# Kernel optimization log

Hardware: AMD Instinct MI355X
Metric: run time of the kernel (lower is better)

The kernel has to match this reference:

```python
import math
import jax
import jax.numpy as jnp
from jax import lax
import numpy as np

D_MODEL = 1024
BATCH = 4
SEQ = 4096
DEPTH = 2

GRID_W = 64

NA_HEADS = 8
NA_HEAD_DIM = 64
NA_WIN_ROWS = 8
NA_WIN_COLS = 16
NA_QBLOCK = 16
NA_KBLOCK = NA_QBLOCK + NA_WIN_COLS
WIDTH_A = NA_HEADS * NA_HEAD_DIM

GLA_HEADS = 4
GLA_DK = 64
GLA_DV = 128
GLA_RANK = 16
GLA_GATE_NORM = 16.0
WIDTH_B = GLA_HEADS * GLA_DV

HGRN_HEADS = 4
HGRN_DIM = 128
WIDTH_C = HGRN_HEADS * HGRN_DIM

SSD_HEADS = 8
SSD_HEAD_DIM = 64
SSD_GROUPS = 2
SSD_STATE = 128
SSD_CONV = 4
SSD_CHUNK = 64
WIDTH_D = SSD_HEADS * SSD_HEAD_DIM
SSD_CONV_CH = WIDTH_D + 2 * SSD_GROUPS * SSD_STATE
CONV_PAD = (SSD_CONV // 2, (SSD_CONV - 1) // 2)

REC_CHUNK = 16

N_EVEN = (DEPTH + 1) // 2
N_ODD = DEPTH // 2
EVEN_SPLITS = (WIDTH_A, WIDTH_A, WIDTH_A, WIDTH_A, GLA_HEADS * GLA_DK, GLA_HEADS * GLA_DK, WIDTH_B, WIDTH_B, GLA_RANK, GLA_RANK)
ODD_SPLITS = (WIDTH_C, WIDTH_C, WIDTH_C, WIDTH_C, WIDTH_C, WIDTH_D, SSD_CONV_CH, SSD_HEADS, SSD_HEADS)
EVEN_IN = 4 * WIDTH_A + 2 * GLA_HEADS * GLA_DK + 2 * WIDTH_B + 2 * GLA_RANK
ODD_IN = 5 * WIDTH_C + WIDTH_D + SSD_CONV_CH + 2 * SSD_HEADS

DEEPNORM_ALPHA = (2 * DEPTH) ** 0.25
DEEPNORM_BETA = (8 * DEPTH) ** -0.25
LN_EPS = 1e-5
RMS_EPS = 1e-6


def split_cols(t, sizes):
    idx = np.cumsum(np.array(sizes))[:-1].tolist()
    return jnp.split(t, idx, axis=-1)


def layer_norm(x, g, b):
    xf = x.astype(jnp.float32)
    mu = jnp.mean(xf, -1, keepdims=True)
    var = jnp.mean(jnp.square(xf - mu), -1, keepdims=True)
    return ((xf - mu) * lax.rsqrt(var + LN_EPS) * g + b).astype(x.dtype)


def rms_norm(x, g):
    xf = x.astype(jnp.float32)
    return xf * lax.rsqrt(jnp.mean(jnp.square(xf), -1, keepdims=True) + RMS_EPS) * g.astype(jnp.float32)


def neighbourhood_attention(q, k, v, rpb):
    bsz, seq, heads, dh = q.shape
    rows = seq // GRID_W
    kr = min(NA_WIN_ROWS, rows)
    ncb = GRID_W // NA_QBLOCK
    r = jnp.arange(rows)
    row_start = jnp.clip(r - kr // 2, 0, rows - kr)
    key_rows = row_start[:, None] + jnp.arange(kr)[None, :]
    blk_start = jnp.clip(jnp.arange(ncb) * NA_QBLOCK - NA_WIN_COLS // 2, 0, GRID_W - NA_KBLOCK)
    key_cols = blk_start[:, None] + jnp.arange(NA_KBLOCK)[None, :]
    q_cols = (jnp.arange(ncb) * NA_QBLOCK)[:, None] + jnp.arange(NA_QBLOCK)[None, :]
    col_start = jnp.clip(q_cols - NA_WIN_COLS // 2, 0, GRID_W - NA_WIN_COLS)
    kc = key_cols[:, None, :]
    cs = col_start[:, :, None]
    col_ok = (kc >= cs) & (kc < cs + NA_WIN_COLS)
    nk = kr * NA_KBLOCK
    valid = jnp.broadcast_to(col_ok[:, :, None, :], (ncb, NA_QBLOCK, kr, NA_KBLOCK)).reshape(ncb, NA_QBLOCK, nk)
    dr_idx = key_rows - r[:, None] + NA_WIN_ROWS - 1
    dc_idx = jnp.clip(kc - q_cols[:, :, None], 1 - NA_WIN_COLS, NA_WIN_COLS - 1) + NA_WIN_COLS - 1
    bias = rpb[:, dr_idx[:, None, None, :, None], dc_idx[None, :, :, None, :]]
    bias = bias.reshape(heads, rows, ncb, NA_QBLOCK, nk).transpose(1, 2, 0, 3, 4).astype(jnp.float32)
    k_grid = k.reshape(bsz, rows, GRID_W, heads, dh)
    v_grid = v.reshape(bsz, rows, GRID_W, heads, dh)
    g_r = key_rows[:, None, :, None]
    g_c = key_cols[None, :, None, :]
    kg = k_grid[:, g_r, g_c].reshape(bsz, rows, ncb, nk, heads, dh)
    vg = v_grid[:, g_r, g_c].reshape(bsz, rows, ncb, nk, heads, dh)
    qb = q.reshape(bsz, rows, ncb, NA_QBLOCK, heads, dh)
    s = jnp.einsum('brnqhd,brnkhd->brnhqk', qb, kg).astype(jnp.float32) * (dh ** -0.5) + bias[None]
    s = jnp.where(valid[None, None, :, None], s, -jnp.inf)
    p = jax.nn.softmax(s, axis=-1).astype(v.dtype)
    o = jnp.einsum('brnhqk,brnkhd->brnqhd', p, vg)
    return o.reshape(bsz, seq, heads, dh)


def chunked_gated_recurrence(q, k, v, log_f):
    bsz, heads, seq, kd = q.shape
    vd = v.shape[-1]
    n = seq // REC_CHUNK
    q, k, log_f = [t.astype(jnp.float32).reshape(bsz, heads, n, REC_CHUNK, kd) for t in (q, k, log_f)]
    v = v.astype(jnp.float32).reshape(bsz, heads, n, REC_CHUNK, vd)
    b = jnp.cumsum(log_f, axis=3)
    mask = jnp.tril(jnp.ones((REC_CHUNK, REC_CHUNK), dtype=bool))
    diff = b[:, :, :, :, None, :] - b[:, :, :, None, :, :]
    decay_ij = jnp.exp(jnp.where(mask[:, :, None], diff, -jnp.inf))
    attn = jnp.einsum('bhnik,bhnjk,bhnijk->bhnij', q, k, decay_ij)
    o = jnp.einsum('bhnij,bhnjv->bhniv', attn, v)
    b_last = b[:, :, :, -1:, :]
    u = jnp.einsum('bhnjk,bhnjv->bhnkv', k * jnp.exp(b_last - b), v)
    chunk_decay = jnp.exp(b_last[:, :, :, 0, :])

    def step(s, inp):
        d, u_n = inp
        return d[..., None] * s + u_n, s

    s0 = jnp.zeros((bsz, heads, kd, vd), jnp.float32)
    _, s_prev = lax.scan(step, s0, (jnp.moveaxis(chunk_decay, 2, 0), jnp.moveaxis(u, 2, 0)))
    s_prev = jnp.moveaxis(s_prev, 0, 2)
    o = o + jnp.einsum('bhnik,bhnkv->bhniv', q * jnp.exp(b), s_prev)
    return o.reshape(bsz, heads, seq, vd)


def bidir_gated_recurrence(q, v, k_fwd, lf_fwd, k_bwd, lf_bwd):
    rev = lambda t: jnp.flip(t, axis=2)
    fwd = chunked_gated_recurrence(q, k_fwd, v, lf_fwd)
    bwd = rev(chunked_gated_recurrence(rev(q), rev(k_bwd), rev(v), rev(lf_bwd)))
    return fwd + bwd


def ssd_chunked(x, a, bm, cm):
    bsz, seq, heads, hp = x.shape
    groups, ns = bm.shape[2], bm.shape[3]
    rep = heads // groups
    n = seq // SSD_CHUNK
    x = x.astype(jnp.float32).reshape(bsz, n, SSD_CHUNK, groups, rep, hp)
    a = a.astype(jnp.float32).reshape(bsz, n, SSD_CHUNK, groups, rep).transpose(0, 3, 4, 1, 2)
    bm = bm.astype(jnp.float32).reshape(bsz, n, SSD_CHUNK, groups, ns)
    cm = cm.astype(jnp.float32).reshape(bsz, n, SSD_CHUNK, groups, ns)
    a_cum = jnp.cumsum(a, axis=-1)
    mask = jnp.tril(jnp.ones((SSD_CHUNK, SSD_CHUNK), dtype=bool))
    seg = jnp.exp(jnp.where(mask, a_cum[..., :, None] - a_cum[..., None, :], -jnp.inf))
    cb = jnp.einsum('bnigs,bnjgs->bgnij', cm, bm)
    y = jnp.einsum('bgnij,bgrnij,bnjgrp->bnigrp', cb, seg, x)
    decay_states = jnp.exp(a_cum[..., -1:] - a_cum)
    states = jnp.einsum('bnjgs,bgrnj,bnjgrp->bngrps', bm, decay_states, x)
    chunk_decay = jnp.exp(a_cum[..., -1])

    def step(s, inp):
        d, st = inp
        return d[..., None, None] * s + st, s

    s0 = jnp.zeros((bsz, groups, rep, hp, ns), jnp.float32)
    _, s_prev = lax.scan(step, s0, (jnp.moveaxis(chunk_decay, 3, 0), jnp.moveaxis(states, 1, 0)))
    s_prev = jnp.moveaxis(s_prev, 0, 1)
    y = y + jnp.einsum('bnigs,bgrni,bngrps->bnigrp', cm, jnp.exp(a_cum), s_prev)
    return y.reshape(bsz, seq, heads, hp)


def even_mixer(h, w_in, rpb, gla_w_up, gla_b, gla_norm_g, w_out):
    bsz, seq, _ = h.shape
    aq, ak, av, ag, bq, bk, bv, bg, lr_f, lr_b = split_cols(h @ w_in, EVEN_SPLITS)

    def heads(t, nh):
        return t.reshape(bsz, seq, nh, -1)

    def bhld(t, nh):
        return heads(t, nh).transpose(0, 2, 1, 3)

    ya = neighbourhood_attention(heads(aq, NA_HEADS), heads(ak, NA_HEADS), heads(av, NA_HEADS), rpb)
    ya = ya.reshape(bsz, seq, WIDTH_A) * jax.nn.silu(ag)

    def log_gate(lr, d):
        z = (lr @ gla_w_up[d] + gla_b[d]).astype(jnp.float32)
        return bhld(jax.nn.log_sigmoid(z) / GLA_GATE_NORM, GLA_HEADS)

    qb = bhld(bq, GLA_HEADS) * (GLA_DK ** -0.5)
    kb = bhld(bk, GLA_HEADS)
    ob = bidir_gated_recurrence(qb, bhld(bv, GLA_HEADS), kb, log_gate(lr_f, 0), kb, log_gate(lr_b, 1))
    ob = rms_norm(ob, gla_norm_g).transpose(0, 2, 1, 3).reshape(bsz, seq, WIDTH_B)
    yb = ob.astype(h.dtype) * jax.nn.silu(bg)
    return jnp.concatenate([ya, yb], axis=-1) @ w_out


def odd_mixer(h, w_in, lb, hgrn_norm_g, conv_w, conv_b, dt_bias, a_log, d_skip, ssm_norm_g, w_out):
    bsz, seq, _ = h.shape
    cq, cf_f, cf_b, ci, cg, dz, dxbc, dt_f, dt_b = split_cols(h @ w_in, ODD_SPLITS)

    def bhld(t, nh):
        return t.reshape(bsz, seq, nh, -1).transpose(0, 2, 1, 3)

    log_lb = jnp.log(lb)
    log_ub = jnp.log1p(-lb)

    def forget(z):
        z = z.astype(jnp.float32)
        log_f = jnp.logaddexp(log_lb, log_ub + jax.nn.log_sigmoid(z))
        k = (1.0 - lb) * jax.nn.sigmoid(-z)
        return bhld(k, HGRN_HEADS), bhld(log_f, HGRN_HEADS)

    k_f, lf_f = forget(cf_f)
    k_b, lf_b = forget(cf_b)
    qc = bhld(cq, HGRN_HEADS) * (HGRN_DIM ** -0.5)
    oc = bidir_gated_recurrence(qc, bhld(ci, HGRN_HEADS), k_f, lf_f, k_b, lf_b)
    oc = rms_norm(oc, hgrn_norm_g).transpose(0, 2, 1, 3).reshape(bsz, seq, WIDTH_C)
    yc = oc.astype(h.dtype) * jax.nn.silu(cg)

    xbc = lax.conv_general_dilated(dxbc, conv_w[:, None, :], (1,), [CONV_PAD],
                                   dimension_numbers=('NWC', 'WIO', 'NWC'),
                                   feature_group_count=SSD_CONV_CH)
    xbc = jax.nn.silu(xbc + conv_b)
    xs, bm, cm = split_cols(xbc, (WIDTH_D, SSD_GROUPS * SSD_STATE, SSD_GROUPS * SSD_STATE))
    xs = xs.reshape(bsz, seq, SSD_HEADS, SSD_HEAD_DIM).astype(jnp.float32)
    bm = bm.reshape(bsz, seq, SSD_GROUPS, SSD_STATE)
    cm = cm.reshape(bsz, seq, SSD_GROUPS, SSD_STATE)

    def dir_inputs(dt_raw, d):
        dt = jax.nn.softplus(dt_raw.astype(jnp.float32) + dt_bias[d].astype(jnp.float32))
        return xs * dt[..., None], dt * (-jnp.exp(a_log[d].astype(jnp.float32)))

    x_fw, a_fw = dir_inputs(dt_f, 0)
    x_bw, a_bw = dir_inputs(dt_b, 1)
    rev = lambda t: jnp.flip(t, axis=1)
    y = (ssd_chunked(x_fw, a_fw, bm, cm)
         + rev(ssd_chunked(rev(x_bw), rev(a_bw), rev(bm), rev(cm)))
# ... rest of the reference not shown
```

## Files before the change

kernel.hip:

```cpp
#include <hip/hip_runtime.h>
#include <hip/hip_cooperative_groups.h>
#include <cstdio>
namespace cg = cooperative_groups;

typedef unsigned short bf16;
using bf16x8 = __attribute__((ext_vector_type(8))) short;
using f32x4 = __attribute__((ext_vector_type(4))) float;

#define M_TOK 16384
#define DM 1024
#define SEQ 4096
#define EVEN_N 3616
#define EVEN_NP 3712
#define ODD_N 4112
#define ODD_NP 4224
#define ALPHA 1.4142135623730951f
#ifndef REPG
#define REPG 1
#endif
#ifndef REPN
#define REPN 1
#endif
#ifndef REP3
#define REP3 1
#endif
#ifndef REPS
#define REPS 1
#endif
#ifndef REP0
#define REP0 1
#endif
#ifndef REPR
#define REPR 1
#endif

#define WS_MOD 0ull
#define WS_LB (WS_MOD + 98304ull)
#define WS_WEI (WS_LB + 2048ull)
#define WS_WEO (WS_WEI + 3712ull * 2048)
#define WS_WOI (WS_WEO + 1024ull * 2048)
#define WS_WOO (WS_WOI + 4224ull * 2048)
#define WS_H (WS_WOO + 1024ull * 2048)
#define WS_PROJ (WS_H + 16384ull * 2048)
#define WS_O (WS_PROJ + 16384ull * 4112 * 2)
#define WS_ST WS_O
#define WS_DEC (WS_O + 2ull * 16384 * 512 * 4)
#define WS_SSQ (WS_DEC + 2ull * 16 * 64 * 128 * 4)
#define WS_BAR (WS_SSQ + 2ull * 16384 * 4)
#define WS_END (WS_BAR + 16384ull)

struct P {
  const float *x, *c, *ada_w, *ada_b, *ln_g, *ln_b, *e_w_in, *e_rpb, *gla_w_up, *gla_b, *gla_g, *e_w_out;
  const float *o_w_in, *hgrn_lb, *hgrn_g, *conv_w, *conv_b, *dt_bias, *a_log, *d_skip, *ssm_g, *o_w_out;
  float* out;
  unsigned char* ws;
};

__device__ __forceinline__ bf16 f2bf(float f) {
  __bf16 h = (__bf16)f;
  return *(bf16*)&h;
}
using u32x4 = __attribute__((ext_vector_type(4))) unsigned;
__device__ __forceinline__ u32x4 gload16_asm(const void* ptr) {
  u32x4 r;
  asm volatile("global_load_dwordx4 %0, %1, off" : "=v"(r) : "v"(ptr));
  return r;
}
__device__ __forceinline__ float bf2f(bf16 h) { return __uint_as_float(((unsigned)h) << 16); }
__device__ __forceinline__ float silu_f(float v) { return v / (1.f + __expf(-v)); }
__device__ __forceinline__ float sigmoid_f(float v) { return 1.f / (1.f + __expf(-v)); }
__device__ __forceinline__ float log_sigmoid_f(float z) { return fminf(z, 0.f) - __logf(1.f + __expf(-fabsf(z))); }
__device__ __forceinline__ float softplus_f(float z) { return fmaxf(z, 0.f) + log1pf(__expf(-fabsf(z))); }
__device__ __forceinline__ float wave_sum(float v) {
#pragma unroll
  for (int o = 32; o > 0; o >>= 1) v += __shfl_xor(v, o, 64);
  return v;
}

__device__ __forceinline__ void transpose_item(const float* __restrict__ src, int N, bf16* __restrict__ dst, int li, unsigned char* smem) {
  float* tile = (float*)smem;
  const int tid = threadIdx.x;
  const int kt = li & 15, ntile = li >> 4;
#pragma unroll
  for (int i = 0; i < 16; ++i) {
    int row = i * 4 + (tid >> 6), col = tid & 63;
    int n = ntile * 64 + col;
    float v = (n < N) ? src[(size_t)(kt * 64 + row) * N + n] : 0.f;
    tile[row * 65 + col] = v;
  }
  __syncthreads();
#pragma unroll
  for (int i = 0; i < 16; ++i) {
    int r = i * 4 + (tid >> 6), cc = tid & 63;
    dst[(size_t)(ntile * 64 + r) * 1024 + kt * 64 + cc] = f2bf(tile[cc * 65 + r]);
  }
}

__device__ __forceinline__ void mod_item(const P& p, int idx, unsigned char* smem) {
  float* cond = (float*)smem;
  float* red = cond + 4096;
  const int tid = threadIdx.x;
  const int l = idx / 192, nc = idx % 192;
  for (int e = tid; e < 4096; e += 256) cond[e] = silu_f(p.c[e]);
  __syncthreads();
  const int kg = tid >> 4, col = tid & 15, n = nc * 16 + col;
  float a0 = 0.f, a1 = 0.f, a2 = 0.f, a3 = 0.f;
  const float* w = p.ada_w + (size_t)l * 1024 * 3072 + n;
#pragma unroll 16
  for (int k = kg * 64; k < kg * 64 + 64; ++k) {
    float wv = w[(size_t)k * 3072];
    a0 += cond[k] * wv; a1 += cond[1024 + k] * wv; a2 += cond[2048 + k] * wv; a3 += cond[3072 + k] * wv;
  }
  red[(kg * 4 + 0) * 16 + col] = a0; red[(kg * 4 + 1) * 16 + col] = a1;
  red[(kg * 4 + 2) * 16 + col] = a2; red[(kg * 4 + 3) * 16 + col] = a3;
  __syncthreads();
  if (tid < 64) {
    const int b = tid >> 4;
    float sum = 0.f;
#pragma unroll
    for (int q = 0; q < 16; ++q) sum += red[(q * 4 + b) * 16 + col];
    float* mod = (float*)(p.ws + WS_MOD);
    mod[(size_t)(l * 4 + b) * 3072 + n] = sum + p.ada_b[l * 3072 + n];
  }
}

__device__ __forceinline__ void phase_setup(const P& p, unsigned char* smem) {
  const int M0 = 384, T0 = M0 + 16 * 58, T1 = T0 + 256, T5 = T1 + 1;
  for (int rep = 0; rep < REP0; ++rep)
  for (int it = blockIdx.x; it < T5; it += gridDim.x) {
    if (it < M0) mod_item(p, it, smem);
    else if (it < T0) transpose_item(p.e_w_in, EVEN_N, (bf16*)(p.ws + WS_WEI), it - M0, smem);
    else if (it < T1) transpose_item(p.e_w_out, 1024, (bf16*)(p.ws + WS_WEO), it - T0, smem);
// ... 77 lines not shown
    if (kt + 1 < 16) {
      const int sn = (kt + 1) % 3;
      if (kt + 2 < 16) {
        asm volatile("s_waitcnt vmcnt(8)"
                     : "+v"(ra[sn][0]), "+v"(ra[sn][1]), "+v"(ra[sn][2]), "+v"(ra[sn][3]), "+v"(rb[sn][0]), "+v"(rb[sn][1]), "+v"(rb[sn][2]), "+v"(rb[sn][3])
                     :: "memory");
      } else {
        asm volatile("s_waitcnt vmcnt(0)"
                     : "+v"(ra[sn][0]), "+v"(ra[sn][1]), "+v"(ra[sn][2]), "+v"(ra[sn][3]), "+v"(rb[sn][0]), "+v"(rb[sn][1]), "+v"(rb[sn][2]), "+v"(rb[sn][3])
                     :: "memory");
      }
      bf16* Aw = As + (buf ^ 1) * 128 * LSTR;
      bf16* Bw = Bs + (buf ^ 1) * 128 * LSTR;
#pragma unroll
      for (int i = 0; i < 4; ++i) {
        *(u32x4*)(Aw + (lrow + i * 32) * LSTR + lsw) = ra[sn][i];
        *(u32x4*)(Bw + (lrow + i * 32) * LSTR + lsw) = rb[sn][i];
      }
    }
    if (kt + 3 < 16) {
#pragma unroll
      for (int i = 0; i < 4; ++i) {
        ra[kt % 3][i] = gload16_asm(Ag + (size_t)i * 32 * 1024 + (kt + 3) * 64);
        rb[kt % 3][i] = gload16_asm(Bg + (size_t)i * 32 * 1024 + (kt + 3) * 64);
      }
    }
    const bf16* Ab = As + buf * 128 * LSTR;
    const bf16* Bb = Bs + buf * 128 * LSTR;
    if (EPI == 2 && kt == 8) {
#pragma unroll
      for (int j = 0; j < 4; ++j) {
        const float inv = 1.f / rsv[j];
#pragma unroll
        for (int i = 0; i < 4; ++i) { acc[i][j][0] *= inv; acc[i][j][1] *= inv; acc[i][j][2] *= inv; acc[i][j][3] *= inv; }
      }
    }
#pragma unroll
    for (int s = 0; s < 2; ++s) {
      bf16x8 wf[4], xf[4];
#pragma unroll
      for (int i = 0; i < 4; ++i) {
        wf[i] = *(const bf16x8*)(Bb + (wn * 64 + i * 16 + (lane & 15)) * LSTR + (((s * 4 + (lane >> 4)) ^ (lane & 7)) * 8));
        xf[i] = *(const bf16x8*)(Ab + (wm * 64 + i * 16 + (lane & 15)) * LSTR + (((s * 4 + (lane >> 4)) ^ (lane & 7)) * 8));
      }
#pragma unroll
      for (int i = 0; i < 4; ++i)
#pragma unroll
        for (int j = 0; j < 4; ++j) acc[i][j] = __builtin_amdgcn_mfma_f32_16x16x32_bf16(wf[i], xf[j], acc[i][j], 0, 0, 0);
    }
    __syncthreads();
  }
#pragma unroll
  for (int i = 0; i < 4; ++i) {
    const int n = n0 + wn * 64 + i * 16 + (lane >> 4) * 4;
#pragma unroll
    for (int j = 0; j < 4; ++j) {
      const int m = m0 + wm * 64 + j * 16 + (lane & 15);
      f32x4 a = acc[i][j];
      if (EPI == 2) { a[0] *= rsv[j]; a[1] *= rsv[j]; a[2] *= rsv[j]; a[3] *= rsv[j]; }
      if (EPI == 0) {
        if (n < nreal) {
          uint2 o;
          o.x = (unsigned)f2bf(a[0]) | ((unsigned)f2bf(a[1]) << 16);
          o.y = (unsigned)f2bf(a[2]) | ((unsigned)f2bf(a[3]) << 16);
          *(uint2*)(C + (size_t)m * ldc + n) = o;
        }
      } else {
        const int b = m >> 12;
        float4 xv = *(const float4*)(X + (size_t)m * 1024 + n);
        float4 g = *(const float4*)(gate + (size_t)b * 3072 + n);
        float4 o;
        o.x = ALPHA * xv.x + g.x * a[0];
        o.y = ALPHA * xv.y + g.y * a[1];
        o.z = ALPHA * xv.z + g.z * a[2];
        o.w = ALPHA * xv.w + g.w * a[3];
        *(float4*)(R + (size_t)m * 1024 + n) = o;
      }
    }
  }
}

template <int EPI>
__device__ __forceinline__ void phase_gemm(const bf16* A, const bf16* Bt, int ntn, unsigned char* smem, bf16* C, int ldc, int nreal,
                           const float* X, float* R, const float* gate, const float* ssqp = nullptr) {
  const int total = (M_TOK / 128) * ntn;
  for (int t = blockIdx.x; t < total; t += gridDim.x) {
    int mt = t / ntn, nt = t % ntn;
    gemm_tile<EPI>(A, Bt, mt * 128, nt * 128, smem, C, ldc, nreal, X, R, gate, ssqp);
  }
}

__device__ __forceinline__ void phase_ln(const P& p, int l, bool write_h) {
  const float* mod = (const float*)(p.ws + WS_MOD);
  bf16* hb = (bf16*)(p.ws + WS_H);
  const int lane = threadIdx.x & 63, wave = threadIdx.x >> 6;
  const float* g = p.ln_g + l * 1024;
  const float* bb = p.ln_b + l * 1024;
  for (int row = blockIdx.x * 4 + wave; row < M_TOK; row += gridDim.x * 4) {
    float* rp = p.out + (size_t)row * 1024;
    float4 v[4];
    float s = 0.f;
#pragma unroll
    for (int q = 0; q < 4; ++q) {
      v[q] = *(const float4*)(rp + (lane + 64 * q) * 4);
      s += v[q].x + v[q].y + v[q].z + v[q].w;
    }
    const float mu = wave_sum(s) * (1.f / 1024.f);
    float s2 = 0.f;
#pragma unroll
    for (int q = 0; q < 4; ++q) {
      float a = v[q].x - mu, b2 = v[q].y - mu, c2 = v[q].z - mu, d2 = v[q].w - mu;
      s2 += a * a + b2 * b2 + c2 * c2 + d2 * d2;
    }
    const float rstd = rsqrtf(wave_sum(s2) * (1.f / 1024.f) + 1e-5f);
    const int b = row >> 12;
#pragma unroll
    for (int q = 0; q < 4; ++q) {
      const int n = (lane + 64 * q) * 4;
      float4 gg = *(const float4*)(g + n), be = *(const float4*)(bb + n);
      float4 o;
      o.x = (v[q].x - mu) * rstd * gg.x + be.x;
      o.y = (v[q].y - mu) * rstd * gg.y + be.y;
      o.z = (v[q].z - mu) * rstd * gg.z + be.z;
      o.w = (v[q].w - mu) * rstd * gg.w + be.w;
      *(float4*)(rp + n) = o;
      if (write_h) {
        const float* md = mod + (size_t)(4 + b) * 3072;
        float4 sh = *(const float4*)(md + n), sc = *(const float4*)(md + 1024 + n);
        uint2 hh;
        hh.x = (unsigned)f2bf(o.x * (1.f + sc.x) + sh.x) | ((unsigned)f2bf(o.y * (1.f + sc.y) + sh.y) << 16);
        hh.y = (unsigned)f2bf(o.z * (1.f + sc.z) + sh.z) | ((unsigned)f2bf(o.w * (1.f + sc.w) + sh.w) << 16);
        *(uint2*)(hb + (size_t)row * 1024 + n) = hh;
      }
    }
  }
}

__device__ __forceinline__ void na_item(const P& p, int item, unsigned char* smem) {
  const int h = item & 7, r = (item >> 3) & 63, b = item >> 9;
  bf16* VT = (bf16*)smem;
  float* RPB = (float*)(VT + 64 * 520);
  const bf16* projb = (const bf16*)(p.ws + WS_PROJ) + (size_t)b * 4096 * EVEN_N;
  bf16* yb = (bf16*)(p.ws + WS_H);
  const int tid = threadIdx.x, lane = tid & 63, n = tid >> 6;
  const int q = lane & 15, g4 = lane >> 4;
  int rs = r - 4; rs = rs < 0 ? 0 : (rs > 56 ? 56 : rs);
#pragma unroll 4
  for (int i = 0; i < 16; ++i) {
    const int pair = i * 256 + tid, key = pair & 511, ch = pair >> 9;
    const int tok = (rs + (key >> 6)) * 64 + (key & 63);
    uint4 u = *(const uint4*)(projb + (size_t)tok * EVEN_N + 1024 + h * 64 + ch * 8);
    bf16* dst = VT + (ch * 8) * 520 + key;
    dst[0 * 520] = (bf16)(u.x & 0xffffu); dst[1 * 520] = (bf16)(u.x >> 16);
    dst[2 * 520] = (bf16)(u.y & 0xffffu); dst[3 * 520] = (bf16)(u.y >> 16);
    dst[4 * 520] = (bf16)(u.z & 0xffffu); dst[5 * 520] = (bf16)(u.z >> 16);
    dst[6 * 520] = (bf16)(u.w & 0xffffu); dst[7 * 520] = (bf16)(u.w >> 16);
  }
  for (int i = tid; i < 465; i += 256) RPB[i] = p.e_rpb[h * 465 + i];
  const int qcol = n * 16 + q;
  const int qtok = r * 64 + qcol;
  const int bs = n == 0 ? 0 : (n == 1 ? 8 : (n == 2 ? 24 : 32));
  const bf16x8 qf0 = *(const bf16x8*)(projb + (size_t)qtok * EVEN_N + h * 64 + g4 * 8);
  const bf16x8 qf1 = *(const bf16x8*)(projb + (size_t)qtok * EVEN_N + h * 64 + 32 + g4 * 8);
  f32x4 st[16];
#pragma unroll
  for (int tt = 0; tt < 16; ++tt) {
    const int ktok = (rs + (tt >> 1)) * 64 + bs + (tt & 1) * 16 + q;
    const bf16* kp = projb + (size_t)ktok * EVEN_N + 512 + h * 64 + g4 * 8;
    bf16x8 kf0 = *(const bf16x8*)kp, kf1 = *(const bf16x8*)(kp + 32);
    f32x4 z = (f32x4){0.f, 0.f, 0.f, 0.f};
// ... 114 lines not shown
      float z = bias;
      z += w[0] * __uint_as_float(u0.x << 16) + w[1] * __uint_as_float(u0.x & 0xffff0000u);
      z += w[2] * __uint_as_float(u0.y << 16) + w[3] * __uint_as_float(u0.y & 0xffff0000u);
      z += w[4] * __uint_as_float(u0.z << 16) + w[5] * __uint_as_float(u0.z & 0xffff0000u);
      z += w[6] * __uint_as_float(u0.w << 16) + w[7] * __uint_as_float(u0.w & 0xffff0000u);
      z += w[8] * __uint_as_float(u1.x << 16) + w[9] * __uint_as_float(u1.x & 0xffff0000u);
      z += w[10] * __uint_as_float(u1.y << 16) + w[11] * __uint_as_float(u1.y & 0xffff0000u);
      z += w[12] * __uint_as_float(u1.z << 16) + w[13] * __uint_as_float(u1.z & 0xffff0000u);
      z += w[14] * __uint_as_float(u1.w << 16) + w[15] * __uint_as_float(u1.w & 0xffff0000u);
      g = log_sigmoid_f(z) * (1.f / 16.f);
      kval = bf2f(row[2304 + ch]);
      qval = bf2f(row[2048 + ch]) * 0.125f;
    } else {
      const float z = bf2f(row[512 + d * 512 + ch]);
      const float e = __expf(-z);
      const float sg = 1.f / (1.f + e);
      kval = (1.f - lb) * e * sg;
      g = __logf(1.f - kval);
      qval = bf2f(row[ch]) * 0.08838834764831845f;
    }
  }
};

template <int MODE>
__device__ __forceinline__ void stage_vt(const bf16* proj, int h, bf16* VT) {
  constexpr int LDP = MODE == 0 ? EVEN_N : ODD_N;
  constexpr int VOFF = MODE == 0 ? 2560 : 1536;
  const int j = threadIdx.x & 63, cgp = threadIdx.x >> 6;
#pragma unroll
  for (int cc = 0; cc < 4; ++cc) {
    const int c = cgp * 4 + cc;
    uint4 u = *(const uint4*)(proj + (size_t)j * LDP + VOFF + h * 128 + c * 8);
    bf16* dst = VT + (c * 8) * 72 + j;
    dst[0 * 72] = (bf16)(u.x & 0xffffu); dst[1 * 72] = (bf16)(u.x >> 16);
    dst[2 * 72] = (bf16)(u.y & 0xffffu); dst[3 * 72] = (bf16)(u.y >> 16);
    dst[4 * 72] = (bf16)(u.z & 0xffffu); dst[5 * 72] = (bf16)(u.z >> 16);
    dst[6 * 72] = (bf16)(u.w & 0xffffu); dst[7 * 72] = (bf16)(u.w >> 16);
  }
}

__device__ __forceinline__ uint2 pack4(f32x4 a) {
  uint2 o;
  o.x = (unsigned)f2bf(a[0]) | ((unsigned)f2bf(a[1]) << 16);
  o.y = (unsigned)f2bf(a[2]) | ((unsigned)f2bf(a[3]) << 16);
  return o;
}

template <int K, int MODE>
__device__ __forceinline__ void rec_pass1_item(const P& p, int item, unsigned char* smem) {
  constexpr int LDP = MODE == 0 ? EVEN_N : ODD_N;
  const int h = item & 3, blk = (item >> 2) & 63, b = item >> 8;
  bf16* KT = (bf16*)smem;
  bf16* VT = KT + 2 * K * 72;
  const bf16* proj = (const bf16*)(p.ws + WS_PROJ) + (size_t)(b * 4096 + blk * 64) * LDP;
  bf16* ST = (bf16*)(p.ws + WS_ST);
  float* DEC = (float*)(p.ws + WS_DEC);
  const int tid = threadIdx.x, lane = tid & 63, wave = tid >> 6;
  bf16* TMP = VT;
  if (MODE == 1) {
#pragma unroll
    for (int i = 0; i < 8; ++i) {
      const int c = i * 256 + tid;
      const int ch = c & 15, j = (c >> 4) & 63, d = c >> 10;
      *(uint4*)(TMP + (d * 64 + j) * 128 + ch * 8) = *(const uint4*)(proj + (size_t)j * LDP + 512 + d * 512 + h * 128 + ch * 8);
    }
  } else {
#pragma unroll
    for (int i = 0; i < 2; ++i) {
      const int c = i * 256 + tid;
      const int ch = c & 7, j = c >> 3;
      *(uint4*)(TMP + j * 64 + ch * 8) = *(const uint4*)(proj + (size_t)j * LDP + 2304 + h * 64 + ch * 8);
    }
    {
      const int ch = tid & 3, j = tid >> 2;
      *(uint4*)(TMP + 4096 + j * 32 + ch * 8) = *(const uint4*)(proj + (size_t)j * LDP + 3584 + ch * 8);
    }
  }
  __syncthreads();
  if (tid < 2 * K) {
    const int d = tid / K, k = tid % K;
    GateC<K, MODE> gc;
    gc.init(p, d, h, k);
    bf16* row = KT + (d * K + k) * 72;
    float r = 0.f;
#pragma unroll 4
    for (int i = 63; i >= 0; --i) {
      const int j = d ? 63 - i : i;
      float g, kv, qv;
      if (MODE == 1) gc.eval_vals(0, TMP[(d * 64 + j) * 128 + k], nullptr, g, kv, qv);
      else gc.eval_vals(0, TMP[j * 64 + k], TMP + 4096 + j * 32 + d * 16, g, kv, qv);
      row[j] = f2bf(kv * __expf(r));
      r += g;
    }
    DEC[(size_t)((((d * 4 + b) * 4 + h) * 64 + blk)) * K + k] = __expf(r);
  }
  __syncthreads();
  stage_vt<MODE>(proj, h, VT);
  __syncthreads();
#pragma unroll 1
  for (int d = 0; d < 2; ++d) {
    f32x4 acc[K / 16][2];
#pragma unroll
    for (int kt = 0; kt < K / 16; ++kt) { acc[kt][0] = (f32x4){0.f, 0.f, 0.f, 0.f}; acc[kt][1] = (f32x4){0.f, 0.f, 0.f, 0.f}; }
#pragma unroll
    for (int ks = 0; ks < 2; ++ks) {
      bf16x8 vf0 = *(const bf16x8*)(VT + ((wave * 2 + 0) * 16 + (lane & 15)) * 72 + ks * 32 + (lane >> 4) * 8);
      bf16x8 vf1 = *(const bf16x8*)(VT + ((wave * 2 + 1) * 16 + (lane & 15)) * 72 + ks * 32 + (lane >> 4) * 8);
#pragma unroll
      for (int kt = 0; kt < K / 16; ++kt) {
        bf16x8 kf = *(const bf16x8*)(KT + (d * K + kt * 16 + (lane & 15)) * 72 + ks * 32 + (lane >> 4) * 8);
        acc[kt][0] = __builtin_amdgcn_mfma_f32_16x16x32_bf16(kf, vf0, acc[kt][0], 0, 0, 0);
        acc[kt][1] = __builtin_amdgcn_mfma_f32_16x16x32_bf16(kf, vf1, acc[kt][1], 0, 0, 0);
      }
    }
    bf16* stb = ST + (size_t)((((d * 4 + b) * 4 + h) * 64 + blk)) * 128 * K;
#pragma unroll
    for (int kt = 0; kt < K / 16; ++kt)
#pragma unroll
      for (int vv = 0; vv < 2; ++vv) {
        const int v = (wave * 2 + vv) * 16 + (lane & 15);
        const int k0 = kt * 16 + (lane >> 4) * 4;
        *(uint2*)(stb + (size_t)v * K + k0) = pack4(acc[kt][vv]);
      }
  }
}

template <int K>
__device__ __forceinline__ void phase_rec_scan(const P& p) {
  bf16* ST = (bf16*)(p.ws + WS_ST);
  const float* DEC = (const float*)(p.ws + WS_DEC);
  constexpr int KV = K / 4;
  const int total = 32 * 128 * KV;
  for (int idx = blockIdx.x * 256 + threadIdx.x; idx < total; idx += gridDim.x * 256) {
    const int kq = idx % KV, v = (idx / KV) & 127, s = idx / (KV * 128);
    const int d = s >> 4;
    float st0 = 0.f, st1 = 0.f, st2 = 0.f, st3 = 0.f;
#pragma unroll 1
    for (int n0 = 0; n0 < 64; n0 += 8) {
      uint2 u[8];
      float4 dc[8];
#pragma unroll
      for (int q = 0; q < 8; ++q) {
        const int blk = d ? 63 - (n0 + q) : (n0 + q);
        u[q] = *(const uint2*)(ST + ((size_t)(s * 64 + blk) * 128 + v) * K + kq * 4);
        dc[q] = *(const float4*)(DEC + (size_t)(s * 64 + blk) * K + kq * 4);
      }
#pragma unroll
      for (int q = 0; q < 8; ++q) {
        const int blk = d ? 63 - (n0 + q) : (n0 + q);
        uint2 o;
        o.x = (unsigned)f2bf(st0) | ((unsigned)f2bf(st1) << 16);
        o.y = (unsigned)f2bf(st2) | ((unsigned)f2bf(st3) << 16);
        *(uint2*)(ST + ((size_t)(s * 64 + blk) * 128 + v) * K + kq * 4) = o;
        st0 = dc[q].x * st0 + __uint_as_float(u[q].x << 16);
        st1 = dc[q].y * st1 + __uint_as_float(u[q].x & 0xffff0000u);
        st2 = dc[q].z * st2 + __uint_as_float(u[q].y << 16);
        st3 = dc[q].w * st3 + __uint_as_float(u[q].y & 0xffff0000u);
      }
    }
  }
}

template <int K, int MODE>
__device__ __forceinline__ void rec_pass3_item(const P& p, int item, unsigned char* smem) {
  constexpr int LDP = MODE == 0 ? EVEN_N : ODD_N;
  constexpr int KS = K + 8;
  constexpr int GOFF = MODE == 0 ? 3072 : 2048;
  constexpr int YOFF = MODE == 0 ? 512 : 0;
  const int h = item & 3, blk = (item >> 2) & 63, b = item >> 8;
  bf16* QI = (bf16*)smem;
  bf16* KI = QI + 64 * KS;
  bf16* VT = KI + 64 * KS;
  bf16* AI = VT + 128 * 72;
  float* CV = (float*)(AI + 64 * 72);
  float* SSQ = CV + K;
  bf16* LRB = (bf16*)(SSQ + 256);
  const bf16* proj = (const bf16*)(p.ws + WS_PROJ) + (size_t)(b * 4096 + blk * 64) * LDP;
  const bf16* ST = (const bf16*)(p.ws + WS_ST);
  bf16* yb = (bf16*)(p.ws + WS_H);
  const int tid = threadIdx.x, lane = tid & 63, wave = tid >> 6;
  stage_vt<MODE>(proj, h, VT);
  f32x4 o[2][4];
#pragma unroll
  for (int vv = 0; vv < 2; ++vv)
#pragma unroll
    for (int it = 0; it < 4; ++it) o[vv][it] = (f32x4){0.f, 0.f, 0.f, 0.f};
#pragma unroll 1
  for (int d = 0; d < 2; ++d) {
    if (d) __syncthreads();
    const bf16* stb = ST + (size_t)((((d * 4 + b) * 4 + h) * 64 + blk)) * 128 * K;
    u32x4 stf[K / 32][2];
#pragma unroll
    for (int ks = 0; ks < K / 32; ++ks)
#pragma unroll
      for (int vv = 0; vv < 2; ++vv)
        stf[ks][vv] = gload16_asm(stb + (size_t)((wave * 2 + vv) * 16 + (lane & 15)) * K + ks * 32 + (lane >> 4) * 8);
    {
      constexpr int QOFF = MODE == 0 ? 2048 : 0;
      const int zoff = MODE == 0 ? 2304 : 512 + d * 512;
#pragma unroll
      for (int i = 0; i < K / 32; ++i) {
        const int c = i * 256 + tid;
        const int ch = c % (K / 8), j = c / (K / 8);
        *(uint4*)(QI + j * KS + ch * 8) = *(const uint4*)(proj + (size_t)j * LDP + QOFF + h * K + ch * 8);
        *(uint4*)(KI + j * KS + ch * 8) = *(const uint4*)(proj + (size_t)j * LDP + zoff + h * K + ch * 8);
      }
      if (MODE == 0 && tid < 128) {
        const int ch = tid & 1, j = tid >> 1;
        *(uint4*)(LRB + j * 16 + ch * 8) = *(const uint4*)(proj + (size_t)j * LDP + 3584 + d * 16 + ch * 8);
      }
    }
    __syncthreads();
    if (tid < 2 * K) {
      const int k = tid % K, half = tid / K;
      GateC<K, MODE> gc;
      gc.init(p, d, h, k);
      float run = 0.f;
      if (half) {
#pragma unroll 4
        for (int i = 32; i < 64; ++i) {
          const int j = d ? 63 - i : i;
          float g, kv, qv;
          gc.eval_vals(QI[j * KS + k], KI[j * KS + k], LRB + j * 16, g, kv, qv);
          run += g;
          QI[j * KS + k] = f2bf(qv * __expf(run));
          KI[j * KS + k] = f2bf(kv * __expf(-run));
        }
      } else {
#pragma unroll 4
        for (int i = 31; i >= 0; --i) {
          const int j = d ? 63 - i : i;
          float g, kv, qv;
          gc.eval_vals(QI[j * KS + k], KI[j * KS + k], LRB + j * 16, g, kv, qv);
          QI[j * KS + k] = f2bf(qv * __expf(-run));
          KI[j * KS + k] = f2bf(kv * __expf(run));
          run += g;
        }
        CV[k] = __expf(run);
      }
    }
    __syncthreads();
    {
      f32x4 a[4];
#pragma unroll
      for (int jt = 0; jt < 4; ++jt) a[jt] = (f32x4){0.f, 0.f, 0.f, 0.f};
#pragma unroll
      for (int ks = 0; ks < K / 32; ++ks) {
        bf16x8 qf = *(const bf16x8*)(QI + (wave * 16 + (lane & 15)) * KS + ks * 32 + (lane >> 4) * 8);
#pragma unroll
        for (int jt = 0; jt < 4; ++jt) {
          bf16x8 kf = *(const bf16x8*)(KI + (jt * 16 + (lane & 15)) * KS + ks * 32 + (lane >> 4) * 8);
          a[jt] = __builtin_amdgcn_mfma_f32_16x16x32_bf16(kf, qf, a[jt], 0, 0, 0);
        }
      }
      const int i = wave * 16 + (lane & 15);
#pragma unroll
      for (int jt = 0; jt < 4; ++jt) {
        const int j0 = jt * 16 + (lane >> 4) * 4;
        f32x4 m;
#pragma unroll
        for (int r = 0; r < 4; ++r) {
          const int j = j0 + r;
          const bool valid = d ? (j >= i) : (j <= i);
          m[r] = valid ? a[jt][r] : 0.f;
        }
        *(uint2*)(AI + i * 72 + j0) = pack4(m);
      }
    }
    __syncthreads();
#pragma unroll
    for (int ks = 0; ks < 2; ++ks) {
      bf16x8 vf0 = *(const bf16x8*)(VT + ((wave * 2 + 0) * 16 + (lane & 15)) * 72 + ks * 32 + (lane >> 4) * 8);
      bf16x8 vf1 = *(const bf16x8*)(VT + ((wave * 2 + 1) * 16 + (lane & 15)) * 72 + ks * 32 + (lane >> 4) * 8);
#pragma unroll
      for (int it = 0; it < 4; ++it) {
        bf16x8 af = *(const bf16x8*)(AI + (it * 16 + (lane & 15)) * 72 + ks * 32 + (lane >> 4) * 8);
        o[0][it] = __builtin_amdgcn_mfma_f32_16x16x32_bf16(vf0, af, o[0][it], 0, 0, 0);
        o[1][it] = __builtin_amdgcn_mfma_f32_16x16x32_bf16(vf1, af, o[1][it], 0, 0, 0);
      }
    }
    if (K == 128) {
      asm volatile("s_waitcnt vmcnt(0)"
                   : "+v"(stf[0][0]), "+v"(stf[0][1]), "+v"(stf[1][0]), "+v"(stf[1][1]), "+v"(stf[K / 32 - 2][0]), "+v"(stf[K / 32 - 2][1]), "+v"(stf[K / 32 - 1][0]), "+v"(stf[K / 32 - 1][1])
                   :: "memory");
    } else {
      asm volatile("s_waitcnt vmcnt(0)" : "+v"(stf[0][0]), "+v"(stf[0][1]), "+v"(stf[1][0]), "+v"(stf[1][1]) :: "memory");
    }
#pragma unroll
    for (int ks = 0; ks < K / 32; ++ks) {
      const int kk = ks * 32 + (lane >> 4) * 8;
      float4 c0 = *(const float4*)(CV + kk), c1 = *(const float4*)(CV + kk + 4);
      bf16x8 sf[2];
#pragma unroll
      for (int vv = 0; vv < 2; ++vv) {
        uint4 u; u.x = stf[ks][vv][0]; u.y = stf[ks][vv][1]; u.z = stf[ks][vv][2]; u.w = stf[ks][vv][3];
        uint4 w;
        w.x = (unsigned)f2bf(__uint_as_float(u.x << 16) * c0.x) | ((unsigned)f2bf(__uint_as_float(u.x & 0xffff0000u) * c0.y) << 16);
        w.y = (unsigned)f2bf(__uint_as_float(u.y << 16) * c0.z) | ((unsigned)f2bf(__uint_as_float(u.y & 0xffff0000u) * c0.w) << 16);
        w.z = (unsigned)f2bf(__uint_as_float(u.z << 16) * c1.x) | ((unsigned)f2bf(__uint_as_float(u.z & 0xffff0000u) * c1.y) << 16);
        w.w = (unsigned)f2bf(__uint_as_float(u.w << 16) * c1.z) | ((unsigned)f2bf(__uint_as_float(u.w & 0xffff0000u) * c1.w) << 16);
        sf[vv] = *(bf16x8*)&w;
      }
#pragma unroll
      for (int it = 0; it < 4; ++it) {
        bf16x8 qf = *(const bf16x8*)(QI + (it * 16 + (lane & 15)) * KS + kk);
        o[0][it] = __builtin_amdgcn_mfma_f32_16x16x32_bf16(sf[0], qf, o[0][it], 0, 0, 0);
        o[1][it] = __builtin_amdgcn_mfma_f32_16x16x32_bf16(sf[1], qf, o[1][it], 0, 0, 0);
      }
    }
  }
  {
    float ss[4];
#pragma unroll
    for (int it = 0; it < 4; ++it) {
      float s = 0.f;
#pragma unroll
      for (int vv = 0; vv < 2; ++vv)
#pragma unroll
        for (int r = 0; r < 4; ++r) s += o[vv][it][r] * o[vv][it][r];
      s += __shfl_xor(s, 16, 64);
      s += __shfl_xor(s, 32, 64);
      ss[it] = s;
    }
    if (lane < 16) {
#pragma unroll
      for (int it = 0; it < 4; ++it) SSQ[wave * 64 + it * 16 + lane] = ss[it];
    }
    __syncthreads();
    const float* gn = MODE == 0 ? p.gla_g : p.hgrn_g;
#pragma unroll
    for (int it = 0; it < 4; ++it) {
      const int i = it * 16 + (lane & 15);
      const float tot = SSQ[i] + SSQ[64 + i] + SSQ[128 + i] + SSQ[192 + i];
      const float rs = rsqrtf(tot * (1.f / 128.f) + 1e-6f);
#pragma unroll
      for (int vv = 0; vv < 2; ++vv) {
        const int v0 = (wave * 2 + vv) * 16 + (lane >> 4) * 4;
        uint2 gu = *(const uint2*)(proj + (size_t)i * LDP + GOFF + h * 128 + v0);
        float4 gg = *(const float4*)(gn + v0);
        f32x4 y;
        y[0] = o[vv][it][0] * rs * gg.x * silu_f(__uint_as_float(gu.x << 16));
        y[1] = o[vv][it][1] * rs * gg.y * silu_f(__uint_as_float(gu.x & 0xffff0000u));
        y[2] = o[vv][it][2] * rs * gg.z * silu_f(__uint_as_float(gu.y << 16));
        y[3] = o[vv][it][3] * rs * gg.w * silu_f(__uint_as_float(gu.y & 0xffff0000u));
        *(uint2*)(yb + (size_t)(b * 4096 + blk * 64 + i) * 1024 + YOFF + h * 128 + v0) = pack4(y);
      }
    }
  }
}

__device__ __forceinline__ void conv8(const P& p, const bf16* projb, int t, int c0, float* o8) {
  float4 b0 = *(const float4*)(p.conv_b + c0), b1 = *(const float4*)(p.conv_b + c0 + 4);
  float a[8] = {b0.x, b0.y, b0.z, b0.w, b1.x, b1.y, b1.z, b1.w};
#pragma unroll
  for (int jt = 0; jt < 4; ++jt) {
    const int tt = t + jt - 2;
    if (tt >= 0 && tt < 4096) {
      uint4 u = *(const uint4*)(projb + (size_t)tt * ODD_N + 3072 + c0);
      float4 w0 = *(const float4*)(p.conv_w + jt * 1024 + c0), w1 = *(const float4*)(p.conv_w + jt * 1024 + c0 + 4);
      a[0] += w0.x * __uint_as_float(u.x << 16); a[1] += w0.y * __uint_as_float(u.x & 0xffff0000u);
      a[2] += w0.z * __uint_as_float(u.y << 16); a[3] += w0.w * __uint_as_float(u.y & 0xffff0000u);
      a[4] += w1.x * __uint_as_float(u.z << 16); a[5] += w1.y * __uint_as_float(u.z & 0xffff0000u);
      a[6] += w1.z * __uint_as_float(u.w << 16); a[7] += w1.w * __uint_as_float(u.w & 0xffff0000u);
    }
  }
#pragma unroll
  for (int e = 0; e < 8; ++e) o8[e] = silu_f(a[e]);
}

__device__ __forceinline__ void ssd_prep_acum(const P& p, const bf16* projb, int blk, int g, float* ACUM, float* DTV, float* TOT) {
  const int lane = threadIdx.x & 63, wave = threadIdx.x >> 6;
#pragma unroll
  for (int q = 0; q < 2; ++q) {
    const int c = wave * 2 + q, dir = c >> 2, rp = c & 3, head = g * 4 + rp;
    const int j = dir ? 63 - lane : lane;
    const int t = blk * 64 + j;
    const float dt = softplus_f(bf2f(projb[(size_t)t * ODD_N + 4096 + dir * 8 + head]) + p.dt_bias[dir * 8 + head]);
    float v = -__expf(p.a_log[dir * 8 + head]) * dt;
#pragma unroll
    for (int off = 1; off < 64; off <<= 1) {
      float tmp = __shfl_up(v, off, 64);
      if (lane >= off) v += tmp;
    }
    ACUM[c * 64 + j] = v;
    DTV[c * 64 + j] = dt;
// ... 269 lines not shown
    w.w = (unsigned)f2bf(__uint_as_float(u.w << 16) * rs) | ((unsigned)f2bf(__uint_as_float(u.w & 0xffff0000u) * rs) << 16);
    *ptr = w;
  }
}


#define XB_TMO      128
#define XB_XCNT(j)  (256  + 64 * (j))
#define XB_XSUB(j)  (1280 + 64 * (j))
#define XB_XGEN(j)  (2304 + 64 * (j))
#define XB_TOP      3328
#define XB_TOPGEN   3392
#define XCD_BAR_WORDS 3456
#define XB_SPIN_CAP (1u << 18)
#define LAS __attribute__((address_space(3)))
__device__ __forceinline__ unsigned xb_ld(unsigned* p) { return __hip_atomic_load(p, __ATOMIC_RELAXED, __HIP_MEMORY_SCOPE_AGENT); }
__device__ __forceinline__ unsigned xb_add(unsigned* p, unsigned v) { return __hip_atomic_fetch_add(p, v, __ATOMIC_RELAXED, __HIP_MEMORY_SCOPE_AGENT); }
__device__ __forceinline__ unsigned xb_xcc_id() { return (unsigned)__builtin_amdgcn_s_getreg((3 << 11) | 20) & 0xFu; }
#define XB_SPIN(cond, bar) do { unsigned _sp = 0; while (cond) { __builtin_amdgcn_s_sleep(1); \
    if ((++_sp & 255u) == 0u) { if (xb_ld(&(bar)[XB_TMO])) break; if (_sp > XB_SPIN_CAP) { atomicAdd(&(bar)[XB_TMO], 1u); break; } } } } while (0)
struct XcdBarrier { unsigned* bar; unsigned x; volatile LAS unsigned* st; };
__device__ __forceinline__ XcdBarrier xcd_barrier_post(unsigned* bar, volatile LAS unsigned* st) {
  XcdBarrier b; b.bar = bar; b.x = xb_xcc_id(); b.st = st;
  if (threadIdx.x == 0) (void)xb_add(&bar[XB_XCNT(b.x)], 1u);
  return b;
}
__device__ __forceinline__ void xcd_barrier_complete(unsigned* bar, unsigned x, unsigned& nloc, unsigned& nx) {
  const unsigned G = gridDim.x * gridDim.y * gridDim.z;
  unsigned sum, cnt, mine, sp = 0u;
  for (;;) {
    sum = 0u; cnt = 0u; mine = 0u;
#pragma unroll
    for (unsigned j = 0; j < 16; ++j) { const unsigned c = xb_ld(&bar[XB_XCNT(j)]); sum += c; cnt += (c > 0u) ? 1u : 0u; mine = (j == x) ? c : mine; }
    if (sum == G) break;
    __builtin_amdgcn_s_sleep(1);
    if ((++sp & 255u) == 0u) { if (xb_ld(&bar[XB_TMO])) break; if (sp > XB_SPIN_CAP) { atomicAdd(&bar[XB_TMO], 1u); break; } }
  }
  nloc = mine > 0u ? mine : 1u; nx = cnt > 0u ? cnt : 1u;
}
__device__ __forceinline__ void xcd_barrier(const XcdBarrier& b) {
  asm volatile("s_waitcnt vmcnt(0)" ::: "memory");
  __syncthreads();
  if (threadIdx.x == 0) {
    unsigned* bar = b.bar;
    __builtin_amdgcn_s_waitcnt(0);
    unsigned nloc = b.st[0], nx = b.st[1];
    if (nloc == 0u) { xcd_barrier_complete(bar, b.x, nloc, nx); b.st[0] = nloc; b.st[1] = nx; }
    const unsigned old = xb_add(&bar[XB_XSUB(b.x)], 1u);
    const unsigned gen = old / nloc;
    if (old + 1u == (gen + 1u) * nloc) {
      __builtin_amdgcn_fence(__ATOMIC_RELEASE, "agent");
      asm volatile("s_waitcnt vmcnt(0)" ::: "memory");
      const unsigned og = xb_add(&bar[XB_TOP], 1u);
      const unsigned tg = og / nx;
      if (og + 1u == (tg + 1u) * nx) xb_add(&bar[XB_TOPGEN], 1u);
      else XB_SPIN(xb_ld(&bar[XB_TOPGEN]) == tg, bar);
      __builtin_amdgcn_fence(__ATOMIC_ACQUIRE, "agent");
      xb_add(&bar[XB_XGEN(b.x)], 1u);
      asm volatile("s_waitcnt vmcnt(0)" ::: "memory");
    } else {
      XB_SPIN(xb_ld(&bar[XB_XGEN(b.x)]) == gen, bar);
      __builtin_amdgcn_fence(__ATOMIC_ACQUIRE, "agent");
      asm volatile("s_waitcnt vmcnt(0)" ::: "memory");
    }
  }
  __syncthreads();
}

#define NPHASE 17
__global__ void __launch_bounds__(256, 2) mega(P p, int ph_lo, int ph_hi) {
  __shared__ __align__(16) unsigned char smem[73728 + 16];
  cg::grid_group grid = cg::this_grid();
  if (ph_lo < 0) grid.sync();
  if (threadIdx.x == 0) *(uint4*)(smem + 73728) = make_uint4(0u, 0u, 0u, 0u);
  __syncthreads();
  XcdBarrier xb = xcd_barrier_post((unsigned*)(p.ws + WS_BAR), (volatile LAS unsigned*)(smem + 73728));
  const float* mod = (const float*)(p.ws + WS_MOD);
#define IN(k) (ph_lo <= (k) && (k) < ph_hi)
#define SYNC(k) if (IN(k) && (k) + 1 < ph_hi) xcd_barrier(xb);
  if (IN(0)) phase_setup(p, smem);
  SYNC(0)
  if (IN(1)) phase_h0(p);
  SYNC(1)
  if (IN(2)) for (int rep = 0; rep < REPG; ++rep)
    phase_gemm<0>((const bf16*)(p.ws + WS_H), (const bf16*)(p.ws + WS_WEI), EVEN_NP / 128, smem,
                  (bf16*)(p.ws + WS_PROJ), EVEN_N, EVEN_N, nullptr, nullptr, nullptr);
  SYNC(2)
  if (IN(3)) {
    for (int it = blockIdx.x; it < 1024; it += gridDim.x) { rec_pass1_item<64, 0>(p, it, smem); __syncthreads(); }
  }
  SYNC(3)
  if (IN(4)) {
    phase_rec_scan<64>(p);
    for (int it = blockIdx.x; it < 2048 * REPN + 16 * 66 + 256; it += gridDim.x) {
      if (it < 2048 * REPN) na_item(p, it & 2047, smem);
      else if (it < 2048 * REPN + 16 * 66) transpose_item(p.o_w_in, ODD_N, (bf16*)(p.ws + WS_WOI), it - 2048 * REPN, smem);
      else transpose_item(p.o_w_out, 1024, (bf16*)(p.ws + WS_WOO), it - 2048 * REPN - 16 * 66, smem);
      __syncthreads();
    }
  }
  SYNC(4)
  if (IN(5)) {
    for (int it = blockIdx.x; it < 1024 * REPR; it += gridDim.x) { rec_pass3_item<64, 0>(p, it & 1023, smem); __syncthreads(); }
  }
  SYNC(5)
  if (IN(6))
    phase_gemm<1>((const bf16*)(p.ws + WS_H), (const bf16*)(p.ws + WS_WEO), 8, smem, nullptr, 0, 0, p.x, p.out,
                  mod + 2048);
  SYNC(6)
  if (IN(7)) phase_ln(p, 0, true);
  SYNC(7)
  if (IN(8)) for (int rep = 0; rep < REPG; ++rep)
    phase_gemm<0>((const bf16*)(p.ws + WS_H), (const bf16*)(p.ws + WS_WOI), ODD_NP / 128, smem,
                  (bf16*)(p.ws + WS_PROJ), ODD_N, ODD_N, nullptr, nullptr, nullptr);
  SYNC(8)
  if (IN(9)) {
    for (int it = blockIdx.x; it < 1024 * REPR; it += gridDim.x) { rec_pass1_item<128, 1>(p, it & 1023, smem); __syncthreads(); }
  }
  SYNC(9)
  if (IN(10)) phase_rec_scan<128>(p);
  SYNC(10)
  if (IN(11)) {
    for (int it = blockIdx.x; it < 1024 * REP3 * REPR; it += gridDim.x) { rec_pass3_item<128, 1>(p, it & 1023, smem); __syncthreads(); }
  }
  SYNC(11)
  if (IN(12)) {
    for (int it = blockIdx.x; it < 512 * REPS; it += gridDim.x) { ssd_pass1_item(p, it & 511, smem); __syncthreads(); }
  }
  SYNC(12)
  if (IN(13)) phase_ssd_scan(p);
  SYNC(13)
  if (IN(14)) {
    for (int it = blockIdx.x; it < 512 * REPS; it += gridDim.x) { ssd_pass3_item(p, it & 511, smem); __syncthreads(); }
  }
  SYNC(14)
  if (IN(15))
    phase_gemm<2>((const bf16*)(p.ws + WS_H), (const bf16*)(p.ws + WS_WOO), 8, smem, nullptr, 0, 0, p.out, p.out,
                  mod + 4 * 3072 + 2048, (const float*)(p.ws + WS_SSQ));
  SYNC(15)
  if (IN(16)) phase_ln(p, 1, false);
}

extern "C" void kernel_launch(void* const* d_in, const int* in_sizes, int n_in, void* d_out, int out_size, void* d_ws,
                              size_t ws_size, hipStream_t stream) {
  static int grid_blocks = 0;
  if (!grid_blocks) {
    int dev = 0, cus = 0, per_cu = 0;
    hipGetDevice(&dev);
    hipDeviceGetAttribute(&cus, hipDeviceAttributeMultiprocessorCount, dev);
    hipOccupancyMaxActiveBlocksPerMultiprocessor(&per_cu, mega, 256, 0);
    if (per_cu < 1) per_cu = 1;
    if (per_cu > 2) per_cu = 2;
    grid_blocks = cus * per_cu;
    if (n_in != 22 || ws_size < WS_END) {
      fprintf(stderr, "kernel_launch: unexpected n_in %d / ws_size %zu (need %llu)\n", n_in, ws_size, (unsigned long long)WS_END);
      grid_blocks = -1;
    }
  }
  if (grid_blocks < 0) return;
  P p{};
  const float** f = (const float**)&p;
  for (int i = 0; i < 22; ++i) f[i] = (const float*)d_in[i];
  p.out = (float*)d_out;
  p.ws = (unsigned char*)d_ws;
#if 1
  if (hipMemsetAsync((char*)d_ws + WS_BAR, 0, 16384, stream) != hipSuccess) { fprintf(stderr, "memset of barrier words failed\n"); return; }
  int lo = 0, hi = NPHASE;
  void* args[] = {&p, &lo, &hi};
  hipError_t e = hipLaunchCooperativeKernel((void*)mega, dim3(grid_blocks), dim3(256), args, 0, stream);
  if (e != hipSuccess) fprintf(stderr, "cooperative launch failed: %s (grid %d)\n", hipGetErrorString(e), grid_blocks);
#else
  for (int ph = 0; ph < NPHASE; ++ph) hipLaunchKernelGGL(mega, dim3(grid_blocks), dim3(256), 0, stream, p, ph, ph + 1);
#endif
}
```

Before: 1.308 ms.

## Schedule GEMM tiles per XCD with atomic work queues; fold mid-chunk decay into scan

GEMM phases now give each XCD a contiguous slice of M-tiles and pull tiles from a per-XCD atomic counter in grouped-M order. The aim is better L2 locality within each XCD and dynamic load balancing in place of a static block-strided loop. Separately, the recurrence pass1 stores a mid-chunk decay factor, and the scan applies it when writing states. This lets pass3 skip its per-element bf16 rescale of the loaded state. The cost is extra workspace, extra loads in the scan, and reliance on per-XCD barrier counters being populated and the queue counters being reset between launches.

```diff
diff --git a/kernel.hip b/kernel.hip
--- a/kernel.hip
+++ b/kernel.hip
@@ -47,7 +47,8 @@
 #define WS_DEC (WS_O + 2ull * 16384 * 512 * 4)
 #define WS_SSQ (WS_DEC + 2ull * 16 * 64 * 128 * 4)
 #define WS_BAR (WS_SSQ + 2ull * 16384 * 4)
-#define WS_END (WS_BAR + 16384ull)
+#define WS_CMID (WS_BAR + 16384ull)
+#define WS_END (WS_CMID + 2ull * 16 * 64 * 128 * 4)
 
 struct P {
   const float *x, *c, *ada_w, *ada_b, *ln_g, *ln_b, *e_w_in, *e_rpb, *gla_w_up, *gla_b, *gla_g, *e_w_out;
@@ -291,10 +292,29 @@
 
 template <int EPI>
 __device__ __forceinline__ void phase_gemm(const bf16* A, const bf16* Bt, int ntn, unsigned char* smem, bf16* C, int ldc, int nreal,
-                           const float* X, float* R, const float* gate, const float* ssqp = nullptr) {
-  const int total = (M_TOK / 128) * ntn;
-  for (int t = blockIdx.x; t < total; t += gridDim.x) {
-    int mt = t / ntn, nt = t % ntn;
+                           const float* X, float* R, const float* gate, unsigned* bar, int gidx, const float* ssqp = nullptr) {
+  volatile unsigned* stw = (volatile unsigned*)(smem + 73728);
+  const unsigned xid = (unsigned)__builtin_amdgcn_s_getreg((3 << 11) | 20) & 0xFu;
+  int xidx = 0, nx = 0;
+#pragma unroll
+  for (int j = 0; j < 16; ++j) {
+    const unsigned c = __hip_atomic_load(&bar[256 + 64 * j], __ATOMIC_RELAXED, __HIP_MEMORY_SCOPE_AGENT);
+    if (c > 0u) { nx++; if ((unsigned)j < xid) xidx++; }
+  }
+  const int mt_lo = (xidx * 128) / nx, mt_hi = ((xidx + 1) * 128) / nx;
+  const int total = (mt_hi - mt_lo) * ntn;
+  unsigned* qc = bar + 3456 + (gidx * 16 + xidx) * 8;
+  for (;;) {
+    __syncthreads();
+    if (threadIdx.x == 0) stw[2] = __hip_atomic_fetch_add(qc, 1u, __ATOMIC_RELAXED, __HIP_MEMORY_SCOPE_AGENT);
+    __syncthreads();
+    const int t = (int)stw[2];
+    if (t >= total) break;
+    const int g8 = t / (8 * ntn), r = t - g8 * 8 * ntn;
+    int mt, nt;
+    const int rows = mt_hi - mt_lo - g8 * 8;
+    const int gm = rows < 8 ? rows : 8;
+    nt = r / gm; mt = mt_lo + g8 * 8 + (r - nt * gm);
     gemm_tile<EPI>(A, Bt, mt * 128, nt * 128, smem, C, ldc, nreal, X, R, gate, ssqp);
   }
 }
@@ -575,7 +595,7 @@
     GateC<K, MODE> gc;
     gc.init(p, d, h, k);
     bf16* row = KT + (d * K + k) * 72;
-    float r = 0.f;
+    float r = 0.f, rhi = 0.f;
 #pragma unroll 4
     for (int i = 63; i >= 0; --i) {
       const int j = d ? 63 - i : i;
@@ -584,8 +604,10 @@
       else gc.eval_vals(0, TMP[j * 64 + k], TMP + 4096 + j * 32 + d * 16, g, kv, qv);
       row[j] = f2bf(kv * __expf(r));
       r += g;
+      if (i == 32) rhi = r;
     }
     DEC[(size_t)((((d * 4 + b) * 4 + h) * 64 + blk)) * K + k] = __expf(r);
+    ((float*)(p.ws + WS_CMID))[(size_t)((((d * 4 + b) * 4 + h) * 64 + blk)) * K + k] = __expf(r - rhi);
   }
   __syncthreads();
   stage_vt<MODE>(proj, h, VT);
@@ -622,6 +644,7 @@
 __device__ __forceinline__ void phase_rec_scan(const P& p) {
   bf16* ST = (bf16*)(p.ws + WS_ST);
   const float* DEC = (const float*)(p.ws + WS_DEC);
+  const float* CMID = (const float*)(p.ws + WS_CMID);
   constexpr int KV = K / 4;
   const int total = 32 * 128 * KV;
   for (int idx = blockIdx.x * 256 + threadIdx.x; idx < total; idx += gridDim.x * 256) {
@@ -631,19 +654,20 @@
 #pragma unroll 1
     for (int n0 = 0; n0 < 64; n0 += 8) {
       uint2 u[8];
-      float4 dc[8];
+      float4 dc[8], cm[8];
 #pragma unroll
       for (int q = 0; q < 8; ++q) {
         const int blk = d ? 63 - (n0 + q) : (n0 + q);
         u[q] = *(const uint2*)(ST + ((size_t)(s * 64 + blk) * 128 + v) * K + kq * 4);
         dc[q] = *(const float4*)(DEC + (size_t)(s * 64 + blk) * K + kq * 4);
+        cm[q] = *(const float4*)(CMID + (size_t)(s * 64 + blk) * K + kq * 4);
       }
 #pragma unroll
       for (int q = 0; q < 8; ++q) {
         const int blk = d ? 63 - (n0 + q) : (n0 + q);
         uint2 o;
-        o.x = (unsigned)f2bf(st0) | ((unsigned)f2bf(st1) << 16);
-        o.y = (unsigned)f2bf(st2) | ((unsigned)f2bf(st3) << 16);
+        o.x = (unsigned)f2bf(st0 * cm[q].x) | ((unsigned)f2bf(st1 * cm[q].y) << 16);
+        o.y = (unsigned)f2bf(st2 * cm[q].z) | ((unsigned)f2bf(st3 * cm[q].w) << 16);
         *(uint2*)(ST + ((size_t)(s * 64 + blk) * 128 + v) * K + kq * 4) = o;
         st0 = dc[q].x * st0 + __uint_as_float(u[q].x << 16);
         st1 = dc[q].y * st1 + __uint_as_float(u[q].x & 0xffff0000u);
@@ -782,18 +806,9 @@
 #pragma unroll
     for (int ks = 0; ks < K / 32; ++ks) {
       const int kk = ks * 32 + (lane >> 4) * 8;
-      float4 c0 = *(const float4*)(CV + kk), c1 = *(const float4*)(CV + kk + 4);
       bf16x8 sf[2];
-#pragma unroll
-      for (int vv = 0; vv < 2; ++vv) {
-        uint4 u; u.x = stf[ks][vv][0]; u.y = stf[ks][vv][1]; u.z = stf[ks][vv][2]; u.w = stf[ks][vv][3];
-        uint4 w;
-        w.x = (unsigned)f2bf(__uint_as_float(u.x << 16) * c0.x) | ((unsigned)f2bf(__uint_as_float(u.x & 0xffff0000u) * c0.y) << 16);
-        w.y = (unsigned)f2bf(__uint_as_float(u.y << 16) * c0.z) | ((unsigned)f2bf(__uint_as_float(u.y & 0xffff0000u) * c0.w) << 16);
-        w.z = (unsigned)f2bf(__uint_as_float(u.z << 16) * c1.x) | ((unsigned)f2bf(__uint_as_float(u.z & 0xffff0000u) * c1.y) << 16);
-        w.w = (unsigned)f2bf(__uint_as_float(u.w << 16) * c1.z) | ((unsigned)f2bf(__uint_as_float(u.w & 0xffff0000u) * c1.w) << 16);
-        sf[vv] = *(bf16x8*)&w;
-      }
+      sf[0] = *(bf16x8*)&stf[ks][0];
+      sf[1] = *(bf16x8*)&stf[ks][1];
 #pragma unroll
       for (int it = 0; it < 4; ++it) {
         bf16x8 qf = *(const bf16x8*)(QI + (it * 16 + (lane & 15)) * KS + kk);
@@ -1229,9 +1244,9 @@
   SYNC(0)
   if (IN(1)) phase_h0(p);
   SYNC(1)
-  if (IN(2)) for (int rep = 0; rep < REPG; ++rep)
+  if (IN(2))
     phase_gemm<0>((const bf16*)(p.ws + WS_H), (const bf16*)(p.ws + WS_WEI), EVEN_NP / 128, smem,
-                  (bf16*)(p.ws + WS_PROJ), EVEN_N, EVEN_N, nullptr, nullptr, nullptr);
+                  (bf16*)(p.ws + WS_PROJ), EVEN_N, EVEN_N, nullptr, nullptr, nullptr, (unsigned*)(p.ws + WS_BAR), 0);
   SYNC(2)
   if (IN(3)) {
     for (int it = blockIdx.x; it < 1024; it += gridDim.x) { rec_pass1_item<64, 0>(p, it, smem); __syncthreads(); }
@@ -1253,13 +1268,13 @@
   SYNC(5)
   if (IN(6))
     phase_gemm<1>((const bf16*)(p.ws + WS_H), (const bf16*)(p.ws + WS_WEO), 8, smem, nullptr, 0, 0, p.x, p.out,
-                  mod + 2048);
+                  mod + 2048, (unsigned*)(p.ws + WS_BAR), 1);
   SYNC(6)
   if (IN(7)) phase_ln(p, 0, true);
   SYNC(7)
-  if (IN(8)) for (int rep = 0; rep < REPG; ++rep)
+  if (IN(8))
     phase_gemm<0>((const bf16*)(p.ws + WS_H), (const bf16*)(p.ws + WS_WOI), ODD_NP / 128, smem,
-                  (bf16*)(p.ws + WS_PROJ), ODD_N, ODD_N, nullptr, nullptr, nullptr);
+                  (bf16*)(p.ws + WS_PROJ), ODD_N, ODD_N, nullptr, nullptr, nullptr, (unsigned*)(p.ws + WS_BAR), 2);
   SYNC(8)
   if (IN(9)) {
     for (int it = blockIdx.x; it < 1024 * REPR; it += gridDim.x) { rec_pass1_item<128, 1>(p, it & 1023, smem); __syncthreads(); }
@@ -1283,7 +1298,7 @@
   SYNC(14)
   if (IN(15))
     phase_gemm<2>((const bf16*)(p.ws + WS_H), (const bf16*)(p.ws + WS_WOO), 8, smem, nullptr, 0, 0, p.out, p.out,
-                  mod + 4 * 3072 + 2048, (const float*)(p.ws + WS_SSQ));
+                  mod + 4 * 3072 + 2048, (unsigned*)(p.ws + WS_BAR), 3, (const float*)(p.ws + WS_SSQ));
   SYNC(15)
   if (IN(16)) phase_ln(p, 1, false);
 }
```

Measured after the change: 1.263 ms. 3.4% less time.
